# Kernel optimization log

Measured on AMD Instinct MI355X. Metric: run time of the kernel, lower is better.

The kernel has to match this reference:

```python
"""Hybrid autoregressive decoder trunk of DEPTH layers with parallel head groups (Hymba-style).

Each layer:
  adaLN: (shift, scale, gate) x 2 = silu(c) @ W_ada + b_ada          c: (BATCH, D_MODEL)
  mixer sub-layer: h = RMSNorm(x) * (1 + scale_a) + shift_a
    one combined input projection h @ W_in, columns partitioned into
      GLA group  : q, k, v, output gate, low-rank decay input  (4 heads, dk=64, dv=128)
      MLA group  : q latent, kv latent, shared rotary key        (4 heads, nope=128, rope=64, v=128)
    GLA: gated linear attention with data-dependent diagonal decay, chunked (chunk 64), head RMSNorm + swish gate
    MLA: low-rank q / kv compression with latent RMSNorm, decoupled rotary key shared over heads,
         per-head QK RMSNorm, causal softmax attention swept in 128-query blocks
    concat [GLA heads | MLA heads] -> one output projection; x += gate_a * out
  channel sub-layer: h = RMSNorm(x) * (1 + scale_f) + shift_f; x += gate_f * (relu(h W1)^2 W2)
Inputs: x (BATCH, SEQ, D_MODEL) f32, c (BATCH, D_MODEL) f32, positions (BATCH, SEQ) int32,
        per-layer weights stacked on a leading DEPTH axis.
Output: (BATCH, SEQ, D_MODEL).
"""
import jax, jax.numpy as jnp
from jax import lax

D_MODEL = 1024
BATCH = 4
SEQ = 8192
DEPTH = 2

GLA_HEADS = 4
GLA_DK = 64
GLA_DV = 128
GLA_GATE_RANK = 16
GLA_TAU = 16.0
GLA_CHUNK = 64
MLA_HEADS = 4
MLA_NOPE = 128
MLA_ROPE = 64
MLA_V = 128
MLA_Q_RANK = 256
MLA_KV_RANK = 128
ROPE_THETA = 10000.0
ATTN_BLOCK = 128
D_GLA = GLA_HEADS * GLA_DV
D_MLA = MLA_HEADS * MLA_V
D_MIX = D_GLA + D_MLA
D_FF = 4 * D_MODEL
N_MOD = 6
RMS_EPS = 1e-6
IN_SIZES = (GLA_HEADS * GLA_DK, GLA_HEADS * GLA_DK, D_GLA, D_GLA, GLA_GATE_RANK,
            MLA_Q_RANK, MLA_KV_RANK, MLA_ROPE)
D_IN = sum(IN_SIZES)


def split_cols(t, sizes):
    idx = []
    acc = 0
    for s in sizes[:-1]:
        acc += s
        idx.append(acc)
    return jnp.split(t, idx, axis=-1)


def rms_norm(x, gain=None):
    xf = x.astype(jnp.float32)
    y = xf * lax.rsqrt(jnp.mean(xf * xf, axis=-1, keepdims=True) + RMS_EPS)
    if gain is not None:
        y = y * gain.astype(jnp.float32)
    return y.astype(x.dtype)


def rope_tables(positions):
    inv_freq = ROPE_THETA ** (-jnp.arange(0, MLA_ROPE, 2, dtype=jnp.float32) / MLA_ROPE)
    ang = positions.astype(jnp.float32)[..., None] * inv_freq
    return jnp.cos(ang), jnp.sin(ang)


def apply_rope(t, cos, sin):
    t = t.astype(jnp.float32)
    half = t.shape[-1] // 2
    t1, t2 = t[..., :half], t[..., half:]
    return jnp.concatenate([t1 * cos - t2 * sin, t2 * cos + t1 * sin], axis=-1)


def gla_chunked(q, k, v, log_a):
    """Causal gated linear attention. q, k, log_a: (B, S, H, dk); v: (B, S, H, dv).
    S_t = diag(alpha_t) S_{t-1} + k_t^T v_t ;  o_t = q_t S_t   (evaluated chunkwise)."""
    B, S, H, dk = q.shape
    dv = v.shape[-1]
    C = GLA_CHUNK
    N = S // C

    def to_chunks(t):
        return t.reshape(B, N, C, H, t.shape[-1]).transpose(1, 0, 3, 2, 4)

    causal = jnp.tril(jnp.ones((C, C), dtype=bool))

    def step(state, inp):
        qc, kc, vc, gc = inp
        b = jnp.cumsum(gc, axis=2)
        o_inter = jnp.einsum('bhcd,bhde->bhce', qc * jnp.exp(b), state)
        diff = b[:, :, :, None, :] - b[:, :, None, :, :]
        decay = jnp.exp(jnp.where(causal[:, :, None], diff, -jnp.inf))
        attn = jnp.sum(qc[:, :, :, None, :] * kc[:, :, None, :, :] * decay, axis=-1)
        o_intra = jnp.einsum('bhij,bhje->bhie', attn, vc)
        b_last = b[:, :, -1:, :]
        k_dec = kc * jnp.exp(b_last - b)
        state = jnp.exp(b_last[:, :, 0, :])[..., None] * state + jnp.einsum('bhcd,bhce->bhde', k_dec, vc)
        return state, o_inter + o_intra

    state0 = jnp.zeros((B, H, dk, dv), dtype=jnp.float32)
    _, o = lax.scan(step, state0, (to_chunks(q), to_chunks(k), to_chunks(v), to_chunks(log_a)))
    return o.transpose(1, 0, 3, 2, 4).reshape(B, S, H, dv)


def mla_attention(q_nope, q_pe, k_nope, k_pe, v):
    """Causal softmax attention over 128-query blocks.
    q_nope (B,S,H,NOPE), q_pe (B,S,H,ROPE), k_nope (B,S,H,NOPE), k_pe (B,S,ROPE) shared, v (B,S,H,V)."""
    B, S, H, _ = q_nope.shape
    NB = S // ATTN_BLOCK
    scale = (MLA_NOPE + MLA_ROPE) ** -0.5
    key_idx = jnp.arange(S)

    def blocks(t):
        return t.reshape(B, NB, ATTN_BLOCK, *t.shape[2:]).swapaxes(0, 1)

    def one_block(args):
        qn, qp, blk = args
        s = (jnp.einsum('bqhd,bkhd->bhqk', qn, k_nope).astype(jnp.float32)
             + jnp.einsum('bqhr,bkr->bhqk', qp, k_pe).astype(jnp.float32)) * scale
        q_idx = blk * ATTN_BLOCK + jnp.arange(ATTN_BLOCK)
        mask = key_idx[None, :] <= q_idx[:, None]
        p = jax.nn.softmax(jnp.where(mask, s, -jnp.inf), axis=-1)
        return jnp.einsum('bhqk,bkhe->bqhe', p.astype(v.dtype), v)

    out = lax.map(one_block, (blocks(q_nope), blocks(q_pe), jnp.arange(NB)))
    return out.swapaxes(0, 1).reshape(B, S, H, v.shape[-1])


def hybrid_mixer(h, cos, sin, w_in, w_gate_up, b_gate, gla_out_norm, q_a_norm, w_q_up,
                 kv_a_norm, w_kv_up, q_norm_nope, k_norm_nope, q_norm_rope, k_norm_rope, w_out):
    B, S, _ = h.shape
    proj = h @ w_in
    g_q, g_k, g_v, g_o, g_a, m_q, m_kv, m_kpe = split_cols(proj, IN_SIZES)

    q = g_q.reshape(B, S, GLA_HEADS, GLA_DK).astype(jnp.float32) * (GLA_DK ** -0.5)
    k = g_k.reshape(B, S, GLA_HEADS, GLA_DK).astype(jnp.float32)
    v = g_v.reshape(B, S, GLA_HEADS, GLA_DV).astype(jnp.float32)
    log_a = jax.nn.log_sigmoid((g_a @ w_gate_up + b_gate).astype(jnp.float32)) / GLA_TAU
    log_a = log_a.reshape(B, S, GLA_HEADS, GLA_DK)
    o = gla_chunked(q, k, v, log_a)
    o = rms_norm(o, gla_out_norm) * jax.nn.silu(g_o.reshape(B, S, GLA_HEADS, GLA_DV).astype(jnp.float32))
    gla_out = o.reshape(B, S, D_GLA).astype(h.dtype)

    qh = (rms_norm(m_q, q_a_norm) @ w_q_up).reshape(B, S, MLA_HEADS, MLA_NOPE + MLA_ROPE)
    q_nope, q_pe = qh[..., :MLA_NOPE], qh[..., MLA_NOPE:]
    q_nope = rms_norm(q_nope, q_norm_nope)
    q_pe = apply_rope(rms_norm(q_pe, q_norm_rope), cos[:, :, None, :], sin[:, :, None, :])
    kv = (rms_norm(m_kv, kv_a_norm) @ w_kv_up).reshape(B, S, MLA_HEADS, MLA_NOPE + MLA_V)
    k_nope, mv = kv[..., :MLA_NOPE], kv[..., MLA_NOPE:]
    k_nope = rms_norm(k_nope, k_norm_nope)
    k_pe = apply_rope(rms_norm(m_kpe, k_norm_rope), cos, sin)
    mla_out = mla_attention(q_nope, q_pe, k_nope, k_pe, mv).reshape(B, S, D_MLA)

    mixed = jnp.concatenate([gla_out, mla_out.astype(gla_out.dtype)], axis=-1)
    return mixed @ w_out


def setup_inputs(seed: int = 0) -> dict:
    key = jax.random.key(seed)
    ks = jax.random.split(key, 24)
    f32 = jnp.float32

    def w(k, shape, fan_in):
        return jax.random.normal(k, shape, f32) * (fan_in ** -0.5)

    def gain(k, shape):
        return 1.0 + 0.02 * jax.random.normal(k, shape, f32)

    x = jax.random.normal(ks[0], (BATCH, SEQ, D_MODEL), f32)
    c = jax.random.normal(ks[1], (BATCH, D_MODEL), f32)
    offsets = jax.random.randint(ks[2], (BATCH, 1), 0, 1024, dtype=jnp.int32)
    positions = (offsets + jnp.arange(SEQ, dtype=jnp.int32)[None, :]).astype(jnp.int32)
    return {
        'x': x,
        'c': c,
        'positions': positions,
        'w_ada': w(ks[3], (DEPTH, D_MODEL, N_MOD * D_MODEL), D_MODEL),
        'b_ada': 0.02 * jax.random.normal(ks[4], (DEPTH, N_MOD * D_MODEL), f32),
        'w_in': w(ks[5], (DEPTH, D_MODEL, D_IN), D_MODEL),
        'w_gate_up': w(ks[6], (DEPTH, GLA_GATE_RANK, GLA_HEADS * GLA_DK), GLA_GATE_RANK),
        'b_gate': 0.1 * jax.random.normal(ks[7], (DEPTH, GLA_HEADS * GLA_DK), f32),
        'gla_out_norm': gain(ks[8], (DEPTH, GLA_DV)),
        'q_a_norm': gain(ks[9], (DEPTH, MLA_Q_RANK)),
        'w_q_up': w(ks[10], (DEPTH, MLA_Q_RANK, MLA_HEADS * (MLA_NOPE + MLA_ROPE)), MLA_Q_RANK),
        'kv_a_norm': gain(ks[11], (DEPTH, MLA_KV_RANK)),
        'w_kv_up': w(ks[12], (DEPTH, MLA_KV_RANK, MLA_HEADS * (MLA_NOPE + MLA_V)), MLA_KV_RANK),
        'q_norm_nope': gain(ks[13], (DEPTH, MLA_NOPE)),
        'k_norm_nope': gain(ks[14], (DEPTH, MLA_NOPE)),
        'q_norm_rope': gain(ks[15], (DEPTH, MLA_ROPE)),
        'k_norm_rope': gain(ks[16], (DEPTH, MLA_ROPE)),
        'w_out': w(ks[17], (DEPTH, D_MIX, D_MODEL), D_MIX),
        'w_mlp_up': w(ks[18], (DEPTH, D_MODEL, D_FF), D_MODEL),
        'w_mlp_down': w(ks[19], (DEPTH, D_FF, D_MODEL), D_FF),
    }


def reference(x, c, positions, w_ada, b_ada, w_in, w_gate_up, b_gate, gla_out_norm, q_a_norm,
              w_q_up, kv_a_norm, w_kv_up, q_norm_nope, k_norm_nope, q_norm_rope, k_norm_rope,
              w_out, w_mlp_up, w_mlp_down):
    cos, sin = rope_tables(positions)
    cond = jax.nn.silu(c)
    for l in range(DEPTH):
        mod = (cond @ w_ada[l] + b_ada[l])[:, None, :]
        shift_a, scale_a, gate_a, shift_f, scale_f, gate_f = jnp.split(mod, N_MOD, axis=-1)
        h = rms_norm(x) * (1.0 + scale_a) + shift_a
        mix = hybrid_mixer(h, cos, sin, w_in[l], w_gate_up[l], b_gate[l], gla_out_norm[l],
                           q_a_norm[l], w_q_up[l], kv_a_norm[l], w_kv_up[l], q_norm_nope[l],
                           k_norm_nope[l], q_norm_rope[l], k_norm_rope[l], w_out[l])
        x = x + gate_a * mix
        h = rms_norm(x) * (1.0 + scale_f) + shift_f
        x = x + gate_f * (jnp.square(jax.nn.relu(h @ w_mlp_up[l])) @ w_mlp_down[l])
    return x
```

## Files before the change

### kernel.hip

```cpp
#include <hip/hip_runtime.h>
#include <hip/hip_bf16.h>
#include <hip/hip_cooperative_groups.h>
#include <cstdio>
#include <cstdint>
#include <cmath>
namespace cg = cooperative_groups;
#define LAS __attribute__((address_space(3)))
__device__ __forceinline__ int opaque_tid() { int t = threadIdx.x; asm volatile("" : "+v"(t)); return t; }
__device__ __forceinline__ int opaque_int(int v) { asm volatile("" : "+s"(v)); return v; }
constexpr int GRID = 256;
namespace pg8 {
#define PG8_LAS __attribute__((address_space(3)))
typedef unsigned short bf16_t;
typedef short bf16x8 __attribute__((ext_vector_type(8)));
typedef float f32x4 __attribute__((ext_vector_type(4)));
typedef unsigned u32x4 __attribute__((ext_vector_type(4)));
constexpr int BM = 256, BK = 64, HALF = 128, HTB = HALF * BK * 2  , STAGE_BYTES = 8 * HTB, NXCD = 8, WGM = 8;

__host__ __device__ __forceinline__ int lds_byte(int r, int c) { const int st = (r >> 4) * 2 + (c >> 5), rr = r & 15, cc = c & 31, ob = rr * 64 + cc * 2; return st * 1024 + (ob ^ (((ob >> 9) & 1) << 5)); }
__host__ __device__ __forceinline__ void stage_rc(int b, int& R, int& C) { const int st = b / 1024, sb = b % 1024, swz = sb ^ (((sb >> 9) & 1) << 5); R = (st >> 1) * 16 + swz / 64; C = (st & 1) * 32 + (swz % 64) / 2; }
__host__ __device__ __forceinline__ int perm32(int rho) { const int n = rho >> 4, i = rho & 15; return 8 * (i >> 2) + 4 * n + (i & 3); }

struct Unit { int pm, pn; };
struct Gemm { const bf16_t* A; const bf16_t* Bt; int M, N, K; };
// ... 342 lines not shown
      pmax = fmaxf(__uint_as_float(rr[0]), __uint_as_float(rr[1])); }
    constexpr float C2 = 1.4426950408889634f * SCALE;
    if (__builtin_expect(__all((pmax - m_reg) * SCALE <= THR), 1)) { mn = m_reg; alpha = 1.f; }
    else { mn = fmaxf(m_reg, pmax); alpha = __builtin_amdgcn_exp2f((m_reg - mn) * C2); m_reg = mn; }
    const float mnL = -mn * C2;
    for (int r = 0; r < 16; ++r) p0[r] = fmaf(p0[r], C2, mnL); for (int r = 0; r < 16; ++r) p1[r] = fmaf(p1[r], C2, mnL);
    for (int r = 0; r < 16; ++r) p0[r] = __builtin_amdgcn_exp2f(p0[r]);
}
__device__ __forceinline__ void finishSM(f32x16& p0, f32x16& p1, float alpha, float& l_reg, bf16x8& pa0, bf16x8& pa1, bf16x8& pa2, bf16x8& pa3) {
    for (int r = 0; r < 16; ++r) p1[r] = __builtin_amdgcn_exp2f(p1[r]);
    float ps = 0; for (int r = 0; r < 16; ++r) ps += p0[r]; for (int r = 0; r < 16; ++r) ps += p1[r];
    { auto rr = __builtin_amdgcn_permlane32_swap(__float_as_uint(ps), __float_as_uint(ps), false, false);
      ps = __uint_as_float(rr[0]) + __uint_as_float(rr[1]); }
    l_reg = l_reg * alpha + ps;
#define PK4(P, B_, OUT) do { unsigned a0 = cvtpk(P[B_+0], P[B_+1]), a1 = cvtpk(P[B_+2], P[B_+3]);                          \
        unsigned b0 = cvtpk(P[B_+4], P[B_+5]), b1 = cvtpk(P[B_+6], P[B_+7]);                                             \
        auto r0 = __builtin_amdgcn_permlane32_swap(a0, b0, false, false); auto r1 = __builtin_amdgcn_permlane32_swap(a1, b1, false, false); \
        u32x4 w = {r0[0], r1[0], r0[1], r1[1]}; OUT = *reinterpret_cast<bf16x8*>(&w); } while (0)
    PK4(p0, 0, pa0); PK4(p0, 8, pa1); PK4(p1, 0, pa2); PK4(p1, 8, pa3);
#undef PK4
}
__device__ __forceinline__ void glds16(const void* gsrc, unsigned lds_dst) { unsigned keep;
    asm volatile("s_mov_b32 %0, m0\n\ts_mov_b32 m0, %2\n\ts_nop 0\n\tglobal_load_lds_dwordx4 %1, off\n\ts_mov_b32 m0, %0" : "=&s"(keep) : "v"(gsrc), "s"(lds_dst) : "memory"); }
__device__ __forceinline__ void qkt(f32x16& p0, f32x16& p1, const char* Kslot, int r32, int hi, const bf16x8* qr, const char* qsp) {
    p0 = f32x16{}; p1 = f32x16{};
    const char* kb[4];
#pragma unroll
    for (int dd = 0; dd < 4; ++dd) kb[dd] = Kslot + KSWZ(r32, (dd * 16 + hi * 8) * 2);
#pragma unroll
    for (int d0 = 0; d0 < 12; ++d0) { const char* a = kb[d0 & 3] + (d0 >> 2) * 128;
        bf16x8 b0 = *reinterpret_cast<const bf16x8*>(a);
        bf16x8 b1 = *reinterpret_cast<const bf16x8*>(a + 32 * KPITCH);
        const bf16x8 qf = d0 < 8 ? qr[d0] : *reinterpret_cast<const bf16x8*>(qsp + (d0 - 8) * 1024);
        p0 = __builtin_amdgcn_mfma_f32_32x32x16_bf16(b0, qf, p0, 0, 0, 0);
        p1 = __builtin_amdgcn_mfma_f32_32x32x16_bf16(b1, qf, p1, 0, 0, 0); }
}
__device__ __forceinline__ void pv_tile(f32x16* o, int vb, bf16x8 pa0, bf16x8 pa1, bf16x8 pa2, bf16x8 pa3) {
#define TRRD(dst, off) asm volatile("ds_read_b64_tr_b16 %0, %1 offset:%2" : "=&v"(dst) : "v"(vb), "i"(off) : "memory")
#define PV_D0(d0) do { s16x4 l0, l1, l2, l3, h0, h1, h2, h3; constexpr int b_ = v_rd_off(d0, 0, 0);     \
        TRRD(l0, b_); TRRD(h0, b_ + 2048); TRRD(l1, b_ + 4096); TRRD(h1, b_ + 6144); TRRD(l2, b_ + 8192); TRRD(h2, b_ + 10240); TRRD(l3, b_ + 12288); TRRD(h3, b_ + 14336); \
        asm volatile("s_waitcnt lgkmcnt(0)" ::: "memory"); SBAR();   \
        o[d0] = __builtin_amdgcn_mfma_f32_32x32x16_bf16(pa0, (bf16x8){l0[0], l0[1], l0[2], l0[3], h0[0], h0[1], h0[2], h0[3]}, o[d0], 0, 0, 0);   \
        o[d0] = __builtin_amdgcn_mfma_f32_32x32x16_bf16(pa1, (bf16x8){l1[0], l1[1], l1[2], l1[3], h1[0], h1[1], h1[2], h1[3]}, o[d0], 0, 0, 0);   \
        o[d0] = __builtin_amdgcn_mfma_f32_32x32x16_bf16(pa2, (bf16x8){l2[0], l2[1], l2[2], l2[3], h2[0], h2[1], h2[2], h2[3]}, o[d0], 0, 0, 0);   \
        o[d0] = __builtin_amdgcn_mfma_f32_32x32x16_bf16(pa3, (bf16x8){l3[0], l3[1], l3[2], l3[3], h3[0], h3[1], h3[2], h3[3]}, o[d0], 0, 0, 0); } while (0)
    PV_D0(0); PV_D0(1); PV_D0(2); PV_D0(3);
#undef PV_D0
#undef TRRD
}
struct BlockRef { const bf16* Q; const bf16* K; const bf16* V; bf16* O; int P0; };
#define WAIT_BAR(N) asm volatile("s_waitcnt vmcnt(" #N ") lgkmcnt(0)\n\ts_barrier" ::: "memory")
__device__ __forceinline__ void attn_block(const BlockRef& cur, char* lds) {
    const int tid = opaque_tid(), wid = __builtin_amdgcn_readfirstlane(tid >> 6), lane = tid & 63, r32 = lane & 31, hi = lane >> 5;
    const int NT = cur.P0 / KVBLK + QB / KVBLK;
    const int qlo = cur.P0 + wid * QBLK, qm = qlo + r32 - 4 * hi;
    char* V_lds = lds; char* K_lds = lds + NSLOT * SHM_V;
    float* ws = (float*)(lds + LDS_WS) + wid * 64; float* li_l = ws, * al_l = ws + 32;
    float m_reg = -1e30f, l_reg = 0; f32x16 o[4] = {};
    const unsigned lds0 = (unsigned)(uintptr_t)lds;
    const int vb0 = (int)lds0 + v_rd_base(lane);
    unsigned kgo[3], vgo[2];
#pragma unroll
    for (int i = 0; i < 3; ++i) { const int ob = (wid * 3 + i) * 1024 + lane * 16, row = ob / 384, rem = ob % 384, g = rem >> 7, cp = (rem & 127) >> 4, c = cp ^ KS3(row);
        kgo[i] = (unsigned)(row * 384 + g * 128 + c * 16); }
#pragma unroll
    for (int i = 0; i < 2; ++i) { const int ob = (wid * 2 + i) * 1024 + lane * 16, st = ob >> 9, rem = ob & 511, kk = (st >> 2) * 8 + (rem >> 6), c = (st & 3) * 32 + ((rem & 63) >> 1);
        const int k = (kk & ~0xC) | ((kk & 4) << 1) | ((kk & 8) >> 1);
        vgo[i] = (unsigned)(k * 256 + c * 2); }
    const char* Kg = (const char*)cur.K; const char* Vg = (const char*)cur.V;
#define DMA_TILE(t, slot) do { const char* kt_ = Kg + (size_t)(t) * (KVBLK * DQ * 2); const char* vt_ = Vg + (size_t)(t) * (KVBLK * DV * 2);                       \
        const unsigned kd_ = lds0 + NSLOT * SHM_V + (slot) * SHM_K + wid * 3072, vd_ = lds0 + (slot) * SHM_V + wid * 2048;                                         \
        glds16(kt_ + kgo[0], (unsigned)__builtin_amdgcn_readfirstlane(kd_)); glds16(kt_ + kgo[1], (unsigned)__builtin_amdgcn_readfirstlane(kd_ + 1024));           \
        glds16(kt_ + kgo[2], (unsigned)__builtin_amdgcn_readfirstlane(kd_ + 2048));                                                                                \
        glds16(vt_ + vgo[0], (unsigned)__builtin_amdgcn_readfirstlane(vd_)); glds16(vt_ + vgo[1], (unsigned)__builtin_amdgcn_readfirstlane(vd_ + 1024)); } while (0)
    DMA_TILE(0, 0); DMA_TILE(1, 1);
    bf16x8 qr[8];
    char* qsp = lds + LDS_QP + wid * 4096 + lane * 16;
#pragma unroll
    for (int d0 = 0; d0 < 8; ++d0) qr[d0] = load8(cur.Q + (size_t)(wid * QBLK + r32) * DQ + d0 * 16 + hi * 8);
#pragma unroll
    for (int d0 = 8; d0 < 12; ++d0) *(bf16x8*)(qsp + (d0 - 8) * 1024) = load8(cur.Q + (size_t)(wid * QBLK + r32) * DQ + d0 * 16 + hi * 8);
    WAIT_BAR(0);
#define RESC(a) do { if (__any((a) < 1.f)) { if (hi == 0) al_l[r32] = (a); asm volatile("s_waitcnt lgkmcnt(0)" ::: "memory");              \
                     for (int d_ = 0; d_ < 4; ++d_) for (int r = 0; r < 16; ++r) o[d_][r] *= al_l[crow(r, hi)]; } } while (0)
#define KBASE(t) ((t) * KVBLK)
#define MASKT(P0_, P1_, t) do { const int kb_ = KBASE(t); if (kb_ + KVBLK - 1 > qlo) mask_tile(P0_, P1_, qm - kb_); } while (0)
    f32x16 p0, p1; float mn, al; bf16x8 pa0, pa1, pa2, pa3;
    int sl = 0, sl2 = 2;
    for (int t = 0; t < NT; ++t) {
        if (t + 2 < NT) DMA_TILE(t + 2, sl2);
        qkt(p0, p1, K_lds + sl * SHM_K, r32, hi, qr, qsp); SBAR();
        MASKT(p0, p1, t); partialSM(p0, p1, m_reg, mn, al);
        RESC(al);
        finishSM(p0, p1, al, l_reg, pa0, pa1, pa2, pa3); SBAR();
        pv_tile(o, vb0 + sl * SHM_V, pa0, pa1, pa2, pa3); SBAR();
        if (t + 2 < NT) WAIT_BAR(5); else WAIT_BAR(0);
        sl2 = sl; sl = (sl == NSLOT - 1) ? 0 : sl + 1;
    }
    if (hi == 0) li_l[r32] = l_reg; asm volatile("s_waitcnt lgkmcnt(0)" ::: "memory");
    float rli[16];
#pragma unroll
    for (int r = 0; r < 16; ++r) rli[r] = __builtin_amdgcn_rcpf(li_l[crow(r, hi)]);
    bf16* Ow = cur.O + (size_t)(wid * QBLK) * LDO;
#pragma unroll
    for (int r = 0; r < 16; ++r) { const int orow = crow(r, hi);
#pragma unroll
        for (int d0 = 0; d0 < 4; ++d0) { const float v = o[d0][r] * rli[r];
            const float vn = __shfl_xor(v, 1);
            if ((r32 & 1) == 0) *(unsigned*)(Ow + (size_t)orow * LDO + d0 * 32 + r32) = cvtpk(v, vn); } }
    WAIT_BAR(0);
#undef RESC
#undef KBASE
#undef MASKT
#undef DMA_TILE
// ... 133 lines not shown
    for (int t = gw; t < T; t += NGW) {
        const bf16_t* pr = proj + (size_t)t * NIN;
        { const u32x2 w = *(const u32x2*)(pr + 1536 + 4 * lane);
          const float q0 = __uint_as_float(w.x << 16), q1 = __uint_as_float(w.x & 0xffff0000u), q2 = __uint_as_float(w.y << 16), q3 = __uint_as_float(w.y & 0xffff0000u);
          const float rr = 1.0f / sqrtf(wave_sum((q0 * q0 + q1 * q1) + (q2 * q2 + q3 * q3)) * (1.0f / 256.0f) + EPS);
          const f32x4 g = *(const f32x4*)(qa + 4 * lane);
          u32x2 o; o.x = pk2(q0 * rr * g[0], q1 * rr * g[1]); o.y = pk2(q2 * rr * g[2], q3 * rr * g[3]); *(u32x2*)(qn + (size_t)t * 256 + 4 * lane) = o; }
        { const unsigned w = *(const unsigned*)(pr + 1792 + 2 * lane);
          const float k0 = __uint_as_float(w << 16), k1 = __uint_as_float(w & 0xffff0000u);
          const float rr = 1.0f / sqrtf(wave_sum(k0 * k0 + k1 * k1) * (1.0f / 128.0f) + EPS);
          const f32x2 g = *(const f32x2*)(kva + 2 * lane);
          *(unsigned*)(kvn + (size_t)t * 128 + 2 * lane) = pk2(k0 * rr * g[0], k1 * rr * g[1]); }
        { float y = bf2f(pr[1920 + lane]);
          const float rr = 1.0f / sqrtf(wave_sum(y * y) * (1.0f / 64.0f) + EPS);
          y = y * rr * kr[lane];
          const float pn = __shfl_xor(y, 32); const int j = lane & 31;
          const float c = cosT[(size_t)t * 32 + j], s = sinT[(size_t)t * 32 + j];
          const float o = lane < 32 ? y * c - pn * s : y * c + pn * s;
          const bf16_t ob = (bf16_t)f2bf(o); const int b = t >> 13, sp = t & 8191;
#pragma unroll
          for (int h = 0; h < 4; ++h) Kb[((size_t)(b * 4 + h) * SEQ + sp) * 192 + 128 + lane] = ob; }
    }
}
__device__ __forceinline__ void gla_pass_a(LAS float* ldsf, const bf16_t* proj, const float* wgu, const float* bg, float* Btab, float* Gst, float* Gdv) {
    const int tid = opaque_tid(), lane = tid & 63, r = lane & 31, hh = lane >> 5, wv = tid >> 6, gw = blockIdx.x * 8 + wv, NGW = GRID * 8;
    LAS float* Bw = ldsf + wv * 4096;
    for (int u = gw; u < 16 * 128 * 2; u += NGW) { const int item = u >> 1, dkb = u & 1;
        const int bh = item >> 7, n = item & 127, b = bh >> 2, h = bh & 3; const size_t row0 = (size_t)b * SEQ + (size_t)n * 64;
        const int dk = 32 * dkb + r;
        float bl;
        { float w[16];
#pragma unroll
          for (int q = 0; q < 16; ++q) w[q] = wgu[q * 256 + h * 64 + dk];
          const float bias = bg[h * 64 + dk];
          float loc[32]; float a = 0.f;
#pragma unroll
          for (int t0 = 0; t0 < 32; t0 += 8) { u32x4 g0[8], g1[8];
#pragma unroll
              for (int i = 0; i < 8; ++i) { const bf16_t* ga = proj + (row0 + 32 * hh + t0 + i) * NIN + 1984; g0[i] = *(const u32x4*)ga; g1[i] = *(const u32x4*)(ga + 8); }
#pragma unroll
              for (int i = 0; i < 8; ++i) { float x = bias;
#pragma unroll
                  for (int e2 = 0; e2 < 4; ++e2) { x += __uint_as_float(g0[i][e2] << 16) * w[2 * e2] + __uint_as_float(g0[i][e2] & 0xffff0000u) * w[2 * e2 + 1];
                                                   x += __uint_as_float(g1[i][e2] << 16) * w[8 + 2 * e2] + __uint_as_float(g1[i][e2] & 0xffff0000u) * w[8 + 2 * e2 + 1]; }
                  a += (fminf(x, 0.f) - __logf(1.0f + __expf(-fabsf(x)))) * (1.0f / 16.0f);
                  loc[t0 + i] = a; } }
          const float tot0 = __shfl(a, r);
          const float off = hh ? tot0 : 0.f;
#pragma unroll
          for (int t = 0; t < 32; ++t) { const float v = loc[t] + off; Bw[(32 * hh + t) * 33 + r] = v; Btab[(row0 + 32 * hh + t) * 256 + h * 64 + dk] = v; }
          asm volatile("s_waitcnt lgkmcnt(0)" ::: "memory");
          bl = Bw[63 * 33 + r]; }
        f32x16 acc[4] = {};
#pragma unroll
        for (int ks = 0; ks < 4; ++ks) { bf16x8 bv;
#pragma unroll
            for (int j = 0; j < 8; ++j) { const int t = 16 * ks + 8 * hh + j;
                bv[j] = (short)f2bf(bf2f(proj[(row0 + t) * NIN + 256 + h * 64 + dk]) * __expf(bl - Bw[t * 33 + r])); }
#pragma unroll
            for (int dvb = 0; dvb < 4; ++dvb) { bf16x8 av;
#pragma unroll
                for (int j = 0; j < 8; ++j) { const int t = 16 * ks + 8 * hh + j; av[j] = (short)proj[(row0 + t) * NIN + 512 + h * 128 + 32 * dvb + r]; }
                acc[dvb] = __builtin_amdgcn_mfma_f32_32x32x16_bf16(av, bv, acc[dvb], 0, 0, 0); } }
#pragma unroll
        for (int dvb = 0; dvb < 4; ++dvb) { float* go = Gst + ((size_t)item * 128 + 32 * dvb) * 64 + dk;
#pragma unroll
            for (int i = 0; i < 16; ++i) go[(size_t)crow(i, hh) * 64] = acc[dvb][i]; }
        if (hh == 0) Gdv[(size_t)item * 64 + dk] = __expf(bl);
        asm volatile("s_waitcnt lgkmcnt(0)" ::: "memory");
    }
}
__device__ __forceinline__ void gla_scan(float* Gst, const float* Gdv) {
    const int gt = blockIdx.x * 512 + opaque_tid(), GT = GRID * 512;
    for (int e = gt; e < 16 * 8192; e += GT) { const int bh = e >> 13, idx = e & 8191, dk = idx & 63;
        float* base = Gst + (size_t)bh * 128 * 8192 + idx; const float* dvp = Gdv + (size_t)bh * 128 * 64 + dk;
        float s = 0.f;
        for (int n0 = 0; n0 < 128; n0 += 16) { float u[16], dd[16];
#pragma unroll
            for (int i = 0; i < 16; ++i) { u[i] = base[(size_t)(n0 + i) * 8192]; dd[i] = dvp[(n0 + i) * 64]; }
#pragma unroll
            for (int i = 0; i < 16; ++i) { base[(size_t)(n0 + i) * 8192] = s; s = dd[i] * s + u[i]; } }
    }
}
__device__ __forceinline__ void gla_pass_c(const bf16_t* proj, const float* Btab, const float* Gst, const float* gout, bf16_t* mixed) {
    const int tid = opaque_tid(), lane = tid & 63, r = lane & 31, hh = lane >> 5, gw = blockIdx.x * 8 + (tid >> 6), NGW = GRID * 8;
    for (int u = gw; u < 16 * 128 * 2; u += NGW) { const int item = u >> 1, tb = __builtin_amdgcn_readfirstlane((u ^ (u >> 11) ^ (u >> 3)) & 1);
        const int bh = item >> 7, n = item & 127, b = bh >> 2, h = bh & 3; const size_t row0 = (size_t)b * SEQ + (size_t)n * 64;
        const int tl = 32 * tb + r;
        bf16x8 qe[4];
        { const bf16_t* qp = proj + (row0 + tl) * NIN + h * 64; const float* bp = Btab + (row0 + tl) * 256 + h * 64;
#pragma unroll
          for (int ks = 0; ks < 4; ++ks) { const u32x4 qw = *(const u32x4*)(qp + 16 * ks + 8 * hh); const f32x4 b0 = *(const f32x4*)(bp + 16 * ks + 8 * hh), b1 = *(const f32x4*)(bp + 16 * ks + 8 * hh + 4);
              u32x4 w; w.x = pk2(__uint_as_float(qw[0] << 16) * 0.125f * __expf(b0[0]), __uint_as_float(qw[0] & 0xffff0000u) * 0.125f * __expf(b0[1]));
                       w.y = pk2(__uint_as_float(qw[1] << 16) * 0.125f * __expf(b0[2]), __uint_as_float(qw[1] & 0xffff0000u) * 0.125f * __expf(b0[3]));
                       w.z = pk2(__uint_as_float(qw[2] << 16) * 0.125f * __expf(b1[0]), __uint_as_float(qw[2] & 0xffff0000u) * 0.125f * __expf(b1[1]));
                       w.w = pk2(__uint_as_float(qw[3] << 16) * 0.125f * __expf(b1[2]), __uint_as_float(qw[3] & 0xffff0000u) * 0.125f * __expf(b1[3]));
              qe[ks] = __builtin_bit_cast(bf16x8, w); } }
        f32x16 o[4] = {};
#pragma unroll
        for (int dvb = 0; dvb < 4; ++dvb) { const float* sp = Gst + ((size_t)item * 128 + 32 * dvb + r) * 64;
#pragma unroll
          for (int ks = 0; ks < 4; ++ks) { const f32x4 s0 = *(const f32x4*)(sp + 16 * ks + 8 * hh), s1 = *(const f32x4*)(sp + 16 * ks + 8 * hh + 4);
              u32x4 sw; sw.x = pk2(s0[0], s0[1]); sw.y = pk2(s0[2], s0[3]); sw.z = pk2(s1[0], s1[1]); sw.w = pk2(s1[2], s1[3]);
              o[dvb] = __builtin_amdgcn_mfma_f32_32x32x16_bf16(qe[ks], __builtin_bit_cast(bf16x8, sw), o[dvb], 0, 0, 0); } }
        for (int sb = 0; sb <= tb; ++sb) {
            f32x16 x = {};
            const int sl = 32 * sb + r; const bf16_t* kp = proj + (row0 + sl) * NIN + 256 + h * 64; const float* bp = Btab + (row0 + sl) * 256 + h * 64;
#pragma unroll
            for (int ks = 0; ks < 4; ++ks) { const u32x4 kw = *(const u32x4*)(kp + 16 * ks + 8 * hh); const f32x4 b0 = *(const f32x4*)(bp + 16 * ks + 8 * hh), b1 = *(const f32x4*)(bp + 16 * ks + 8 * hh + 4);
                u32x4 w; w.x = pk2(__uint_as_float(kw[0] << 16) * __expf(-b0[0]), __uint_as_float(kw[0] & 0xffff0000u) * __expf(-b0[1]));
                         w.y = pk2(__uint_as_float(kw[1] << 16) * __expf(-b0[2]), __uint_as_float(kw[1] & 0xffff0000u) * __expf(-b0[3]));
                         w.z = pk2(__uint_as_float(kw[2] << 16) * __expf(-b1[0]), __uint_as_float(kw[2] & 0xffff0000u) * __expf(-b1[1]));
                         w.w = pk2(__uint_as_float(kw[3] << 16) * __expf(-b1[2]), __uint_as_float(kw[3] & 0xffff0000u) * __expf(-b1[3]));
                x = __builtin_amdgcn_mfma_f32_32x32x16_bf16(__builtin_bit_cast(bf16x8, w), qe[ks], x, 0, 0, 0); }
            if (sb == tb) {
#pragma unroll
                for (int i = 0; i < 16; ++i) if (crow(i, hh) > r) x[i] = 0.f; }
#pragma unroll
            for (int s2 = 0; s2 < 2; ++s2) { u32x4 xw; xw.x = pk2(x[8 * s2], x[8 * s2 + 1]); xw.y = pk2(x[8 * s2 + 2], x[8 * s2 + 3]); xw.z = pk2(x[8 * s2 + 4], x[8 * s2 + 5]); xw.w = pk2(x[8 * s2 + 6], x[8 * s2 + 7]);
#pragma unroll
                for (int dvb = 0; dvb < 4; ++dvb) { bf16x8 vb;
#pragma unroll
                    for (int j = 0; j < 8; ++j) { const int sk = 32 * sb + 16 * s2 + 8 * (j >> 2) + 4 * hh + (j & 3); vb[j] = (short)proj[(row0 + sk) * NIN + 512 + h * 128 + 32 * dvb + r]; }
                    o[dvb] = __builtin_amdgcn_mfma_f32_32x32x16_bf16(__builtin_bit_cast(bf16x8, xw), vb, o[dvb], 0, 0, 0); } } }
        float gn[4];
#pragma unroll
        for (int dvb = 0; dvb < 4; ++dvb) gn[dvb] = gout[32 * dvb + r];
#pragma unroll
        for (int i = 0; i < 16; ++i) { const int t = 32 * tb + crow(i, hh);
            const float tot = half_sum32((o[0][i] * o[0][i] + o[1][i] * o[1][i]) + (o[2][i] * o[2][i] + o[3][i] * o[3][i]));
            const float rr = __builtin_amdgcn_rsqf(tot * (1.0f / 128.0f) + EPS);
#pragma unroll
            for (int dvb = 0; dvb < 4; ++dvb) { const float g = bf2f(proj[(row0 + t) * NIN + 1024 + h * 128 + 32 * dvb + r]);
                const float val = o[dvb][i] * rr * gn[dvb] * (g * __builtin_amdgcn_rcpf(1.0f + __expf(-g)));
                mixed[(row0 + t) * DM + h * 128 + 32 * dvb + r] = (bf16_t)f2bf(val); } }
    }
}
}
#define XB_TMO      128
#define XB_XCNT(j)  (256  + 64 * (j))
#define XB_XSUB(j)  (1280 + 64 * (j))
#define XB_XGEN(j)  (2304 + 64 * (j))
#define XB_TOP      3328
#define XB_TOPGEN   3392
#define XCD_BAR_WORDS 3456
#define XB_SPIN_CAP (1u << 18)

__device__ __forceinline__ unsigned xb_ld(unsigned* p)              { return __hip_atomic_load(p, __ATOMIC_RELAXED, __HIP_MEMORY_SCOPE_AGENT); }
__device__ __forceinline__ unsigned xb_add(unsigned* p, unsigned v) { return __hip_atomic_fetch_add(p, v, __ATOMIC_RELAXED, __HIP_MEMORY_SCOPE_AGENT); }
__device__ __forceinline__ unsigned xb_xcc_id() { return (unsigned)__builtin_amdgcn_s_getreg((3 << 11) | 20) & 0xFu; }
#define XB_SPIN(cond, bar) do { unsigned _sp = 0; while (cond) { __builtin_amdgcn_s_sleep(1); \
    if ((++_sp & 255u) == 0u) { if (xb_ld(&(bar)[XB_TMO])) break; if (_sp > XB_SPIN_CAP) { atomicAdd(&(bar)[XB_TMO], 1u); break; } } } } while (0)

struct XcdBarrier {
    unsigned* bar; unsigned x;
    volatile LAS unsigned* st;
};

// ... 113 lines not shown
    grid.sync();
    prenorm_rows(x_in, HN, RSS, mod, 1024);
    for (int l = 0; l < DEPTH; ++l) { unsigned char* wl = ws + WS_W + (size_t)l * W_LAYER; const float* modl = mod + (size_t)l * 4 * NMOD;
        bias_rows((const bf16_t*)(wl + W_IN), NIN, modl, 0, BIAS + (size_t)l * 4 * NIN);
        bias_rows((const bf16_t*)(wl + W_1), DFF, modl, 3072, BIAS + 2 * 4 * NIN + (size_t)l * 4 * DFF); }
    GSYNC();

    }
#pragma unroll 1
    for (int l = 0; l < DEPTH; ++l) {
        const float* modl = mod + (size_t)l * 4 * NMOD;
        unsigned char* wl = ws + WS_W + (size_t)l * W_LAYER;
        const float* xin = l == 0 ? x_in : xout;
#if (PHM >> 2) & 1
        REPEAT(2) { pg8::Gemm g{HN, (const bf16_t*)(wl + W_IN), T, NIN, DM}; pg8::StaticOrder S; S.init(T, NIN, G, (int)blockIdx.x);
          pg8::EpiBf16<0> E{PROJ, NIN, BIAS + (size_t)l * 4 * NIN, 0, 0, 1.f, RSS + (size_t)(2 * l) * T, NIN};
          pg8::gemm_phase<pg8::EpiBf16<0>, pg8::StaticOrder, true, true>(ldsl, g, S, E); }
#endif
        GSYNC();
#if (PHM >> 3) & 1
        REPEAT(3) prep_tokens(PROJ, QN, KVN, KB_, a.in[9] + l * 256, a.in[11] + l * 128, a.in[16] + l * 64, cosT, sinT);
#endif
#if (PHM >> 4) & 1
        REPEAT(4) gla_pass_a(ldsf, PROJ, a.in[6] + (size_t)l * 16 * 256, a.in[7] + l * 256, BT, GST, GDV);
#endif
        GSYNC();
#if (PHM >> 5) & 1
        REPEAT(5) { int kq = 256; asm volatile("" : "+s"(kq));
          pg8::Gemm g{QN, (const bf16_t*)(wl + W_Q), T, 512, kq}; pg8::StaticOrder S; S.init(T, 512, G, (int)blockIdx.x);
          pg8::EpiQN E{QB_, a.in[13] + l * 128, (PG8_LAS float*)(ldsl + EPI_OFF)};
          pg8::gemm_phase<pg8::EpiQN, pg8::StaticOrder, true, true>(ldsl, g, S, E); }
#endif
#if (PHM >> 13) & 1
        REPEAT(5) { int kq = 256; asm volatile("" : "+s"(kq));
          pg8::Gemm g{QN, (const bf16_t*)(wl + W_Q) + 512 * 256, T, 256, kq}; pg8::StaticOrder S; S.init(T, 256, G, (int)blockIdx.x);
          pg8::EpiQR E{QB_, a.in[15] + l * 64, cosT, sinT};
          pg8::gemm_phase<pg8::EpiQR, pg8::StaticOrder, true, true>(ldsl, g, S, E); }
#endif
#if (PHM >> 6) & 1
        REPEAT(5) { int kk = 128; asm volatile("" : "+s"(kk));
          pg8::Gemm g{KVN, (const bf16_t*)(wl + W_KV), T, 1024, kk}; pg8::StaticOrder S; S.init(T, 1024, G, (int)blockIdx.x);
          pg8::EpiKV E{KB_, VB_, a.in[14] + l * 128, (PG8_LAS float*)(ldsl + EPI_OFF)};
          pg8::gemm_phase<pg8::EpiKV, pg8::StaticOrder, true, true>(ldsl, g, S, E); }
#endif
#if (PHM >> 7) & 1
        gla_scan(GST, GDV);
#endif
        GSYNC();
#if (PHM >> 8) & 1
        REPEAT(8) att::attn_phase((char*)lds, (const att::bf16*)QB_, (const att::bf16*)KB_, (const att::bf16*)VB_, (att::bf16*)HN);
#endif
        __syncthreads();
#if (PHM >> 9) & 1
        REPEAT(9) gla_pass_c(PROJ, BT, GST, a.in[8] + l * 128, HN);
#endif
        GSYNC();
#if (PHM >> 10) & 1
        { pg8::Gemm g{HN, (const bf16_t*)(wl + W_O), T, DM, DM}; pg8::StaticOrder S; S.init(T, DM, G, (int)blockIdx.x);
          pg8::EpiResGate E{xin, xout, modl + 2048, AN1, modl + 4096, RSS + (size_t)(2 * l + 1) * T};
          pg8::gemm_phase<pg8::EpiResGate, pg8::StaticOrder, true, true>(ldsl, g, S, E); }
#endif
        GSYNC();
#if (PHM >> 11) & 1
        REPEAT(11) { pg8::Gemm g{AN1, (const bf16_t*)(wl + W_1), T, DFF, DM}; pg8::StaticOrder S; S.init(T, DFF, G, (int)blockIdx.x);
          pg8::EpiBf16<2> E{HB, DFF, BIAS + 2 * 4 * NIN + (size_t)l * 4 * DFF, 0, 0, 1.f, RSS + (size_t)(2 * l + 1) * T, DFF};
          pg8::gemm_phase<pg8::EpiBf16<2>, pg8::StaticOrder, true, true>(ldsl, g, S, E); }
#endif
        GSYNC();
#if (PHM >> 12) & 1
        { pg8::Gemm g{HB, (const bf16_t*)(wl + W_2), T, DM, DFF}; pg8::StaticOrder S; S.init(T, DM, G, (int)blockIdx.x);
          const bool more = l + 1 < DEPTH;
          pg8::EpiResGate E{xout, xout, modl + 5120, more ? HN : nullptr, mod + (size_t)(l + 1) * 4 * NMOD + 1024, RSS + (size_t)(2 * l + 2) * T};
          pg8::gemm_phase<pg8::EpiResGate, pg8::StaticOrder, true, true>(ldsl, g, S, E); }
#endif
        if (l + 1 < DEPTH) GSYNC();
    }
}
// ... 24 lines not shown
```

Before: 3.084 ms.

## Pipeline LDS reads in attention QK/PV and stage GLA tiles through LDS

The attention inner loop now issues K-tile LDS reads three steps ahead with explicit waitcnt, double-buffers the transposed V reads in the PV product, and keeps all of Q in registers instead of part in LDS. The GLA chunk passes (pass A and pass C) now stage the key, value and gate tiles into per-wave LDS with 16-byte coalesced global loads, replacing scattered 2-byte global gathers. Pass C also writes its output through LDS so the global stores are vectorized. The scan loop is unrolled deeper. The cost is higher register pressure from extra Q registers and in-flight buffers, plus more LDS traffic.

```diff
diff --git a/kernel.hip b/kernel.hip
--- a/kernel.hip
+++ b/kernel.hip
@@ -388,30 +388,45 @@
 }
 __device__ __forceinline__ void glds16(const void* gsrc, unsigned lds_dst) { unsigned keep;
     asm volatile("s_mov_b32 %0, m0\n\ts_mov_b32 m0, %2\n\ts_nop 0\n\tglobal_load_lds_dwordx4 %1, off\n\ts_mov_b32 m0, %0" : "=&s"(keep) : "v"(gsrc), "s"(lds_dst) : "memory"); }
-__device__ __forceinline__ void qkt(f32x16& p0, f32x16& p1, const char* Kslot, int r32, int hi, const bf16x8* qr, const char* qsp) {
+#define KRD(dst, a, off) asm volatile("ds_read_b128 %0, %1 offset:%2" : "=&v"(dst) : "v"(a), "i"(off) : "memory")
+#define KWAIT(n, x, y) asm volatile("s_waitcnt lgkmcnt(" #n ")" : "+v"(x), "+v"(y) :: "memory")
+__device__ __forceinline__ void qkt(f32x16& p0, f32x16& p1, unsigned kslot, int r32, int hi, const bf16x8* qr) {
+    unsigned ka[4];
+#pragma unroll
+    for (int dd = 0; dd < 4; ++dd) ka[dd] = kslot + KSWZ(r32, (dd * 16 + hi * 8) * 2);
+    bf16x8 a0, a1, b0, b1, c0, c1;
     p0 = f32x16{}; p1 = f32x16{};
-    const char* kb[4];
-#pragma unroll
-    for (int dd = 0; dd < 4; ++dd) kb[dd] = Kslot + KSWZ(r32, (dd * 16 + hi * 8) * 2);
-#pragma unroll
-    for (int d0 = 0; d0 < 12; ++d0) { const char* a = kb[d0 & 3] + (d0 >> 2) * 128;
-        bf16x8 b0 = *reinterpret_cast<const bf16x8*>(a);
-        bf16x8 b1 = *reinterpret_cast<const bf16x8*>(a + 32 * KPITCH);
-        const bf16x8 qf = d0 < 8 ? qr[d0] : *reinterpret_cast<const bf16x8*>(qsp + (d0 - 8) * 1024);
-        p0 = __builtin_amdgcn_mfma_f32_32x32x16_bf16(b0, qf, p0, 0, 0, 0);
-        p1 = __builtin_amdgcn_mfma_f32_32x32x16_bf16(b1, qf, p1, 0, 0, 0); }
-}
+#define ISSUE(X, d0) do { KRD(X##0, ka[(d0) & 3], ((d0) >> 2) * 128); KRD(X##1, ka[(d0) & 3], ((d0) >> 2) * 128 + 32 * KPITCH); } while (0)
+#define USE(X, d0, n) do { KWAIT(n, X##0, X##1); p0 = __builtin_amdgcn_mfma_f32_32x32x16_bf16(X##0, qr[d0], p0, 0, 0, 0); p1 = __builtin_amdgcn_mfma_f32_32x32x16_bf16(X##1, qr[d0], p1, 0, 0, 0); } while (0)
+    ISSUE(a, 0); ISSUE(b, 1); ISSUE(c, 2);
+    USE(a, 0, 4); ISSUE(a, 3); USE(b, 1, 4); ISSUE(b, 4); USE(c, 2, 4); ISSUE(c, 5);
+    USE(a, 3, 4); ISSUE(a, 6); USE(b, 4, 4); ISSUE(b, 7); USE(c, 5, 4); ISSUE(c, 8);
+    USE(a, 6, 4); ISSUE(a, 9); USE(b, 7, 4); ISSUE(b, 10); USE(c, 8, 4); ISSUE(c, 11);
+    USE(a, 9, 4); USE(b, 10, 2); USE(c, 11, 0);
+#undef ISSUE
+#undef USE
+}
+#undef KRD
+#undef KWAIT
 __device__ __forceinline__ void pv_tile(f32x16* o, int vb, bf16x8 pa0, bf16x8 pa1, bf16x8 pa2, bf16x8 pa3) {
 #define TRRD(dst, off) asm volatile("ds_read_b64_tr_b16 %0, %1 offset:%2" : "=&v"(dst) : "v"(vb), "i"(off) : "memory")
-#define PV_D0(d0) do { s16x4 l0, l1, l2, l3, h0, h1, h2, h3; constexpr int b_ = v_rd_off(d0, 0, 0);     \
-        TRRD(l0, b_); TRRD(h0, b_ + 2048); TRRD(l1, b_ + 4096); TRRD(h1, b_ + 6144); TRRD(l2, b_ + 8192); TRRD(h2, b_ + 10240); TRRD(l3, b_ + 12288); TRRD(h3, b_ + 14336); \
-        asm volatile("s_waitcnt lgkmcnt(0)" ::: "memory"); SBAR();   \
-        o[d0] = __builtin_amdgcn_mfma_f32_32x32x16_bf16(pa0, (bf16x8){l0[0], l0[1], l0[2], l0[3], h0[0], h0[1], h0[2], h0[3]}, o[d0], 0, 0, 0);   \
-        o[d0] = __builtin_amdgcn_mfma_f32_32x32x16_bf16(pa1, (bf16x8){l1[0], l1[1], l1[2], l1[3], h1[0], h1[1], h1[2], h1[3]}, o[d0], 0, 0, 0);   \
-        o[d0] = __builtin_amdgcn_mfma_f32_32x32x16_bf16(pa2, (bf16x8){l2[0], l2[1], l2[2], l2[3], h2[0], h2[1], h2[2], h2[3]}, o[d0], 0, 0, 0);   \
-        o[d0] = __builtin_amdgcn_mfma_f32_32x32x16_bf16(pa3, (bf16x8){l3[0], l3[1], l3[2], l3[3], h3[0], h3[1], h3[2], h3[3]}, o[d0], 0, 0, 0); } while (0)
-    PV_D0(0); PV_D0(1); PV_D0(2); PV_D0(3);
-#undef PV_D0
+#define RD8(S, d0) do { constexpr int b_ = v_rd_off(d0, 0, 0); TRRD(S##l0, b_); TRRD(S##h0, b_ + 2048); TRRD(S##l1, b_ + 4096); TRRD(S##h1, b_ + 6144); \
+        TRRD(S##l2, b_ + 8192); TRRD(S##h2, b_ + 10240); TRRD(S##l3, b_ + 12288); TRRD(S##h3, b_ + 14336); } while (0)
+#define MM4(S, d0) do {   \
+        o[d0] = __builtin_amdgcn_mfma_f32_32x32x16_bf16(pa0, (bf16x8){S##l0[0], S##l0[1], S##l0[2], S##l0[3], S##h0[0], S##h0[1], S##h0[2], S##h0[3]}, o[d0], 0, 0, 0);   \
+        o[d0] = __builtin_amdgcn_mfma_f32_32x32x16_bf16(pa1, (bf16x8){S##l1[0], S##l1[1], S##l1[2], S##l1[3], S##h1[0], S##h1[1], S##h1[2], S##h1[3]}, o[d0], 0, 0, 0);   \
+        o[d0] = __builtin_amdgcn_mfma_f32_32x32x16_bf16(pa2, (bf16x8){S##l2[0], S##l2[1], S##l2[2], S##l2[3], S##h2[0], S##h2[1], S##h2[2], S##h2[3]}, o[d0], 0, 0, 0);   \
+        o[d0] = __builtin_amdgcn_mfma_f32_32x32x16_bf16(pa3, (bf16x8){S##l3[0], S##l3[1], S##l3[2], S##l3[3], S##h3[0], S##h3[1], S##h3[2], S##h3[3]}, o[d0], 0, 0, 0); } while (0)
+    s16x4 Al0, Al1, Al2, Al3, Ah0, Ah1, Ah2, Ah3, Bl0, Bl1, Bl2, Bl3, Bh0, Bh1, Bh2, Bh3;
+    RD8(A, 0); RD8(B, 1);
+    asm volatile("s_waitcnt lgkmcnt(8)" ::: "memory"); SBAR(); MM4(A, 0); SBAR();
+    RD8(A, 2);
+    asm volatile("s_waitcnt lgkmcnt(8)" ::: "memory"); SBAR(); MM4(B, 1); SBAR();
+    RD8(B, 3);
+    asm volatile("s_waitcnt lgkmcnt(8)" ::: "memory"); SBAR(); MM4(A, 2); SBAR();
+    asm volatile("s_waitcnt lgkmcnt(0)" ::: "memory"); SBAR(); MM4(B, 3);
+#undef MM4
+#undef RD8
 #undef TRRD
 }
 struct BlockRef { const bf16* Q; const bf16* K; const bf16* V; bf16* O; int P0; };
@@ -440,13 +455,13 @@
         glds16(kt_ + kgo[2], (unsigned)__builtin_amdgcn_readfirstlane(kd_ + 2048));                                                                                \
         glds16(vt_ + vgo[0], (unsigned)__builtin_amdgcn_readfirstlane(vd_)); glds16(vt_ + vgo[1], (unsigned)__builtin_amdgcn_readfirstlane(vd_ + 1024)); } while (0)
     DMA_TILE(0, 0); DMA_TILE(1, 1);
-    bf16x8 qr[8];
-    char* qsp = lds + LDS_QP + wid * 4096 + lane * 16;
-#pragma unroll
-    for (int d0 = 0; d0 < 8; ++d0) qr[d0] = load8(cur.Q + (size_t)(wid * QBLK + r32) * DQ + d0 * 16 + hi * 8);
-#pragma unroll
-    for (int d0 = 8; d0 < 12; ++d0) *(bf16x8*)(qsp + (d0 - 8) * 1024) = load8(cur.Q + (size_t)(wid * QBLK + r32) * DQ + d0 * 16 + hi * 8);
+    bf16x8 qr[12];
+#pragma unroll
+    for (int d0 = 0; d0 < 12; ++d0) qr[d0] = load8(cur.Q + (size_t)(wid * QBLK + r32) * DQ + d0 * 16 + hi * 8);
     WAIT_BAR(0);
+    __builtin_amdgcn_s_waitcnt(0);
+#pragma unroll
+    for (int d0 = 0; d0 < 12; ++d0) asm volatile("" : "+v"(qr[d0]));
 #define RESC(a) do { if (__any((a) < 1.f)) { if (hi == 0) al_l[r32] = (a); asm volatile("s_waitcnt lgkmcnt(0)" ::: "memory");              \
                      for (int d_ = 0; d_ < 4; ++d_) for (int r = 0; r < 16; ++r) o[d_][r] *= al_l[crow(r, hi)]; } } while (0)
 #define KBASE(t) ((t) * KVBLK)
@@ -455,7 +470,7 @@
     int sl = 0, sl2 = 2;
     for (int t = 0; t < NT; ++t) {
         if (t + 2 < NT) DMA_TILE(t + 2, sl2);
-        qkt(p0, p1, K_lds + sl * SHM_K, r32, hi, qr, qsp); SBAR();
+        qkt(p0, p1, lds0 + NSLOT * SHM_V + sl * SHM_K, r32, hi, qr); SBAR();
         MASKT(p0, p1, t); partialSM(p0, p1, m_reg, mn, al);
         RESC(al);
         finishSM(p0, p1, al, l_reg, pa0, pa1, pa2, pa3); SBAR();
@@ -635,12 +650,19 @@
           for (int h = 0; h < 4; ++h) Kb[((size_t)(b * 4 + h) * SEQ + sp) * 192 + 128 + lane] = ob; }
     }
 }
-__device__ __forceinline__ void gla_pass_a(LAS float* ldsf, const bf16_t* proj, const float* wgu, const float* bg, float* Btab, float* Gst, float* Gdv) {
+__device__ __forceinline__ void gla_pass_a(LAS unsigned char* ldsl, const bf16_t* __restrict__ proj, const float* __restrict__ wgu, const float* __restrict__ bg, float* __restrict__ Btab, float* __restrict__ Gst, float* __restrict__ Gdv) {
     const int tid = opaque_tid(), lane = tid & 63, r = lane & 31, hh = lane >> 5, wv = tid >> 6, gw = blockIdx.x * 8 + wv, NGW = GRID * 8;
-    LAS float* Bw = ldsf + wv * 4096;
+    LAS float* Bw = (LAS float*)(ldsl + wv * 16384);
+    LAS unsigned char* Tl = ldsl + wv * 16384 + 8192;
+    LAS bf16_t* Th = (LAS bf16_t*)Tl;
     for (int u = gw; u < 16 * 128 * 2; u += NGW) { const int item = u >> 1, dkb = u & 1;
         const int bh = item >> 7, n = item & 127, b = bh >> 2, h = bh & 3; const size_t row0 = (size_t)b * SEQ + (size_t)n * 64;
         const int dk = 32 * dkb + r;
+        { const bf16_t* kp = proj + (row0 + (lane >> 3)) * NIN + 256 + h * 64 + (lane & 7) * 8; u32x4 sv[8];
+#pragma unroll
+          for (int i = 0; i < 8; ++i) sv[i] = *(const u32x4*)(kp + (size_t)(8 * i) * NIN);
+#pragma unroll
+          for (int i = 0; i < 8; ++i) *(LAS u32x4*)(Tl + (8 * i + (lane >> 3)) * 128 + (lane & 7) * 16) = sv[i]; }
         float bl;
         { float w[16];
 #pragma unroll
@@ -661,45 +683,67 @@
           const float tot0 = __shfl(a, r);
           const float off = hh ? tot0 : 0.f;
 #pragma unroll
-          for (int t = 0; t < 32; ++t) { const float v = loc[t] + off; Bw[(32 * hh + t) * 33 + r] = v; Btab[(row0 + 32 * hh + t) * 256 + h * 64 + dk] = v; }
-          asm volatile("s_waitcnt lgkmcnt(0)" ::: "memory");
-          bl = Bw[63 * 33 + r]; }
+          for (int t = 0; t < 32; ++t) { const float v = loc[t] + off; Bw[(32 * hh + t) * 32 + r] = v; Btab[(row0 + 32 * hh + t) * 256 + h * 64 + dk] = v; }
+          bl = Bw[63 * 32 + r]; }
+        bf16x8 bv[4];
+#pragma unroll
+        for (int ks = 0; ks < 4; ++ks) { u32x4 w;
+#pragma unroll
+            for (int j2 = 0; j2 < 4; ++j2) { const int t = 16 * ks + 8 * hh + 2 * j2;
+                w[j2] = pk2(bf2f(Th[t * 64 + dk]) * __expf(bl - Bw[t * 32 + r]), bf2f(Th[(t + 1) * 64 + dk]) * __expf(bl - Bw[(t + 1) * 32 + r])); }
+            bv[ks] = __builtin_bit_cast(bf16x8, w); }
         f32x16 acc[4] = {};
 #pragma unroll
-        for (int ks = 0; ks < 4; ++ks) { bf16x8 bv;
-#pragma unroll
-            for (int j = 0; j < 8; ++j) { const int t = 16 * ks + 8 * hh + j;
-                bv[j] = (short)f2bf(bf2f(proj[(row0 + t) * NIN + 256 + h * 64 + dk]) * __expf(bl - Bw[t * 33 + r])); }
-#pragma unroll
-            for (int dvb = 0; dvb < 4; ++dvb) { bf16x8 av;
-#pragma unroll
-                for (int j = 0; j < 8; ++j) { const int t = 16 * ks + 8 * hh + j; av[j] = (short)proj[(row0 + t) * NIN + 512 + h * 128 + 32 * dvb + r]; }
-                acc[dvb] = __builtin_amdgcn_mfma_f32_32x32x16_bf16(av, bv, acc[dvb], 0, 0, 0); } }
+        for (int half = 0; half < 2; ++half) {
+            { const bf16_t* vp = proj + (row0 + 32 * half + (lane >> 4)) * NIN + 512 + h * 128 + (lane & 15) * 8; u32x4 sv[8];
+#pragma unroll
+              for (int i = 0; i < 8; ++i) sv[i] = *(const u32x4*)(vp + (size_t)(4 * i) * NIN);
+#pragma unroll
+              for (int i = 0; i < 8; ++i) *(LAS u32x4*)(Tl + (4 * i + (lane >> 4)) * 256 + (lane & 15) * 16) = sv[i]; }
+#pragma unroll
+            for (int k2 = 0; k2 < 2; ++k2)
+#pragma unroll
+                for (int dvb = 0; dvb < 4; ++dvb) { bf16x8 av;
+#pragma unroll
+                    for (int j = 0; j < 8; ++j) av[j] = (short)Th[(16 * k2 + 8 * hh + j) * 128 + 32 * dvb + r];
+                    acc[dvb] = __builtin_amdgcn_mfma_f32_32x32x16_bf16(av, bv[2 * half + k2], acc[dvb], 0, 0, 0); } }
 #pragma unroll
         for (int dvb = 0; dvb < 4; ++dvb) { float* go = Gst + ((size_t)item * 128 + 32 * dvb) * 64 + dk;
 #pragma unroll
             for (int i = 0; i < 16; ++i) go[(size_t)crow(i, hh) * 64] = acc[dvb][i]; }
         if (hh == 0) Gdv[(size_t)item * 64 + dk] = __expf(bl);
-        asm volatile("s_waitcnt lgkmcnt(0)" ::: "memory");
-    }
-}
-__device__ __forceinline__ void gla_scan(float* Gst, const float* Gdv) {
+    }
+}
+__device__ __forceinline__ void gla_scan(float* __restrict__ Gst, const float* __restrict__ Gdv) {
     const int gt = blockIdx.x * 512 + opaque_tid(), GT = GRID * 512;
     for (int e = gt; e < 16 * 8192; e += GT) { const int bh = e >> 13, idx = e & 8191, dk = idx & 63;
         float* base = Gst + (size_t)bh * 128 * 8192 + idx; const float* dvp = Gdv + (size_t)bh * 128 * 64 + dk;
         float s = 0.f;
-        for (int n0 = 0; n0 < 128; n0 += 16) { float u[16], dd[16];
-#pragma unroll
-            for (int i = 0; i < 16; ++i) { u[i] = base[(size_t)(n0 + i) * 8192]; dd[i] = dvp[(n0 + i) * 64]; }
-#pragma unroll
-            for (int i = 0; i < 16; ++i) { base[(size_t)(n0 + i) * 8192] = s; s = dd[i] * s + u[i]; } }
-    }
-}
-__device__ __forceinline__ void gla_pass_c(const bf16_t* proj, const float* Btab, const float* Gst, const float* gout, bf16_t* mixed) {
-    const int tid = opaque_tid(), lane = tid & 63, r = lane & 31, hh = lane >> 5, gw = blockIdx.x * 8 + (tid >> 6), NGW = GRID * 8;
+        for (int n0 = 0; n0 < 128; n0 += 32) { float u[32], dd[32];
+#pragma unroll
+            for (int i = 0; i < 32; ++i) { u[i] = base[(size_t)(n0 + i) * 8192]; dd[i] = dvp[(n0 + i) * 64]; }
+#pragma unroll
+            for (int i = 0; i < 32; ++i) { base[(size_t)(n0 + i) * 8192] = s; s = dd[i] * s + u[i]; } }
+    }
+}
+__device__ __forceinline__ void gla_pass_c(LAS unsigned char* ldsl, const bf16_t* __restrict__ proj, const float* __restrict__ Btab, const float* __restrict__ Gst, const float* __restrict__ gout, bf16_t* __restrict__ mixed) {
+    const int tid = opaque_tid(), lane = tid & 63, r = lane & 31, hh = lane >> 5, wv = tid >> 6, gw = blockIdx.x * 8 + wv, NGW = GRID * 8;
+    LAS unsigned char* Lw = ldsl + wv * 16384;
+    LAS bf16_t* Lh = (LAS bf16_t*)Lw;
+    const int crw = lane >> 4, ccl = lane & 15;
     for (int u = gw; u < 16 * 128 * 2; u += NGW) { const int item = u >> 1, tb = __builtin_amdgcn_readfirstlane((u ^ (u >> 11) ^ (u >> 3)) & 1);
         const int bh = item >> 7, n = item & 127, b = bh >> 2, h = bh & 3; const size_t row0 = (size_t)b * SEQ + (size_t)n * 64;
         const int tl = 32 * tb + r;
+        { const bf16_t* vp = proj + (row0 + crw) * NIN + 512 + h * 128 + ccl * 8; u32x4 sv[8];
+#pragma unroll
+          for (int i = 0; i < 8; ++i) sv[i] = *(const u32x4*)(vp + (size_t)(4 * i) * NIN);
+#pragma unroll
+          for (int i = 0; i < 8; ++i) *(LAS u32x4*)(Lw + (4 * i + crw) * 256 + ccl * 16) = sv[i];
+          if (tb) {
+#pragma unroll
+              for (int i = 0; i < 8; ++i) sv[i] = *(const u32x4*)(vp + (size_t)(32 + 4 * i) * NIN);
+#pragma unroll
+              for (int i = 0; i < 8; ++i) *(LAS u32x4*)(Lw + (32 + 4 * i + crw) * 256 + ccl * 16) = sv[i]; } }
         bf16x8 qe[4];
         { const bf16_t* qp = proj + (row0 + tl) * NIN + h * 64; const float* bp = Btab + (row0 + tl) * 256 + h * 64;
 #pragma unroll
@@ -734,19 +778,27 @@
 #pragma unroll
                 for (int dvb = 0; dvb < 4; ++dvb) { bf16x8 vb;
 #pragma unroll
-                    for (int j = 0; j < 8; ++j) { const int sk = 32 * sb + 16 * s2 + 8 * (j >> 2) + 4 * hh + (j & 3); vb[j] = (short)proj[(row0 + sk) * NIN + 512 + h * 128 + 32 * dvb + r]; }
+                    for (int j = 0; j < 8; ++j) { const int sk = 32 * sb + 16 * s2 + 8 * (j >> 2) + 4 * hh + (j & 3); vb[j] = (short)Lh[sk * 128 + 32 * dvb + r]; }
                     o[dvb] = __builtin_amdgcn_mfma_f32_32x32x16_bf16(__builtin_bit_cast(bf16x8, xw), vb, o[dvb], 0, 0, 0); } } }
+        { const bf16_t* gp = proj + (row0 + 32 * tb + crw) * NIN + 1024 + h * 128 + ccl * 8; u32x4 sv[8];
+#pragma unroll
+          for (int i = 0; i < 8; ++i) sv[i] = *(const u32x4*)(gp + (size_t)(4 * i) * NIN);
+#pragma unroll
+          for (int i = 0; i < 8; ++i) *(LAS u32x4*)(Lw + (4 * i + crw) * 256 + ccl * 16) = sv[i]; }
         float gn[4];
 #pragma unroll
         for (int dvb = 0; dvb < 4; ++dvb) gn[dvb] = gout[32 * dvb + r];
 #pragma unroll
-        for (int i = 0; i < 16; ++i) { const int t = 32 * tb + crow(i, hh);
+        for (int i = 0; i < 16; ++i) { const int tr = crow(i, hh);
             const float tot = half_sum32((o[0][i] * o[0][i] + o[1][i] * o[1][i]) + (o[2][i] * o[2][i] + o[3][i] * o[3][i]));
             const float rr = __builtin_amdgcn_rsqf(tot * (1.0f / 128.0f) + EPS);
 #pragma unroll
-            for (int dvb = 0; dvb < 4; ++dvb) { const float g = bf2f(proj[(row0 + t) * NIN + 1024 + h * 128 + 32 * dvb + r]);
+            for (int dvb = 0; dvb < 4; ++dvb) { const float g = bf2f(Lh[tr * 128 + 32 * dvb + r]);
                 const float val = o[dvb][i] * rr * gn[dvb] * (g * __builtin_amdgcn_rcpf(1.0f + __expf(-g)));
-                mixed[(row0 + t) * DM + h * 128 + 32 * dvb + r] = (bf16_t)f2bf(val); } }
+                Lh[(32 + tr) * 128 + 32 * dvb + r] = (bf16_t)f2bf(val); } }
+        { bf16_t* mp = mixed + (row0 + 32 * tb + crw) * DM + h * 128 + ccl * 8;
+#pragma unroll
+          for (int i = 0; i < 8; ++i) *(u32x4*)(mp + (size_t)(4 * i) * DM) = *(const LAS u32x4*)(Lw + (32 + 4 * i + crw) * 256 + ccl * 16); }
     }
 }
 }
@@ -906,7 +958,7 @@
         REPEAT(3) prep_tokens(PROJ, QN, KVN, KB_, a.in[9] + l * 256, a.in[11] + l * 128, a.in[16] + l * 64, cosT, sinT);
 #endif
 #if (PHM >> 4) & 1
-        REPEAT(4) gla_pass_a(ldsf, PROJ, a.in[6] + (size_t)l * 16 * 256, a.in[7] + l * 256, BT, GST, GDV);
+        REPEAT(4) gla_pass_a(ldsl, PROJ, a.in[6] + (size_t)l * 16 * 256, a.in[7] + l * 256, BT, GST, GDV);
 #endif
         GSYNC();
 #if (PHM >> 5) & 1
@@ -936,7 +988,7 @@
 #endif
         __syncthreads();
 #if (PHM >> 9) & 1
-        REPEAT(9) gla_pass_c(PROJ, BT, GST, a.in[8] + l * 128, HN);
+        REPEAT(9) gla_pass_c(ldsl, PROJ, BT, GST, a.in[8] + l * 128, HN);
 #endif
         GSYNC();
 #if (PHM >> 10) & 1
```

Measured after the change: 2.957 ms. 1.04x faster.
